# Performance work log

Measured on AMD Instinct MI355X. Metric: run time of the kernel, lower is better.

## Reference

```python
"""One inference step (DEPTH layers) of a hybrid chunk-causal streaming encoder.

Per layer: h = RMSNorm(x); ONE combined input projection h @ w_in whose columns are split among
  * head group A (Conformer convolution module, 512 channels): GLU -> causal depthwise conv (width 31)
    -> LayerNorm over channels -> swish
  * head group B (differential attention, 4 heads, q/k head dim 64 per map, value dim 128):
    softmax(q1 k1^T + bias) - lambda * softmax(q2 k2^T + bias) over the block-causal chunk mask,
    T5 relative-position bias (32 buckets, table shared by all layers), per-head RMSNorm * (1 - lambda_init)
  outputs concatenated over groups -> ONE output projection -> residual add;
then h2 = RMSNorm(x); PEER product-key single-neuron expert retrieval (16384 experts, 8 heads, top-16)
-> residual add. A final RMSNorm closes the trunk.

Inputs:
  x_prompt   (BATCH, SEQ, D_MODEL)            first SEQ frames of BATCH new streams (positions 0..SEQ-1)
  x_sample   (DEC_BATCH, DEC_SEQ, D_MODEL)    next frames of DEC_BATCH running streams (positions PAST_LEN..)
  cache_k    (DEPTH, DEC_BATCH, PAST_LEN, N_HEADS, 2, HEAD_DIM)  cached k1/k2 rows
  cache_v    (DEPTH, DEC_BATCH, PAST_LEN, N_HEADS, V_DIM)        cached value rows
  state_conv (DEPTH, DEC_BATCH, CONV_WIDTH-1, C_CONV)            last GLU outputs feeding the depthwise conv
  + weights.
Returns the tuple
  (y_prompt  (BATCH, SEQ, D_MODEL),
   y_sample  (DEC_BATCH, DEC_SEQ, D_MODEL),
   k_prompt  (DEPTH, BATCH, SEQ, N_HEADS, 2, HEAD_DIM),
   v_prompt  (DEPTH, BATCH, SEQ, N_HEADS, V_DIM),
   conv_prompt (DEPTH, BATCH, CONV_WIDTH-1, C_CONV),
   k_sample  (DEPTH, DEC_BATCH, DEC_SEQ, N_HEADS, 2, HEAD_DIM),
   v_sample  (DEPTH, DEC_BATCH, DEC_SEQ, N_HEADS, V_DIM),
   conv_sample (DEPTH, DEC_BATCH, CONV_WIDTH-1, C_CONV)).
"""
import math
import jax, jax.numpy as jnp
from jax import lax

D_MODEL = 1024
BATCH = 16
SEQ = 2048
DEPTH = 1
DEC_BATCH = 8
DEC_SEQ = 64
PAST_LEN = 2048

CHUNK = 64
D_MIX = D_MODEL
C_CONV = D_MIX // 2
CONV_WIDTH = 31
N_HEADS = 4
HEAD_DIM = (D_MIX - C_CONV) // (2 * N_HEADS)
V_DIM = 2 * HEAD_DIM
QK_WIDTH = N_HEADS * 2 * HEAD_DIM
ATTN_WIDTH = N_HEADS * V_DIM
D_IN = 2 * C_CONV + 2 * QK_WIDTH + ATTN_WIDTH
N_BUCKETS = 32
MAX_DISTANCE = 128
Q_BLOCK = 128
N_KEYS = 128
N_EXPERTS = N_KEYS * N_KEYS
R_HEADS = 8
TOPK = 16
D_QUERY = 256
D_HALF = D_QUERY // 2
PEER_BLOCK = 128
EPS = 1e-6
NEG = -1e30


def _lambda_init(layer):
    return 0.8 - 0.6 * math.exp(-0.3 * layer)


def _rmsnorm(x, g):
    xf = x.astype(jnp.float32)
    y = xf * lax.rsqrt(jnp.mean(xf * xf, axis=-1, keepdims=True) + EPS)
    return (y * g.astype(jnp.float32)).astype(x.dtype)


def _rel_bucket(rel):
    nb = N_BUCKETS // 2
    max_exact = nb // 2
    ret = jnp.where(rel > 0, nb, 0)
    n = jnp.abs(rel)
    nf = jnp.maximum(n, 1).astype(jnp.float32)
    large = max_exact + (jnp.log(nf / max_exact) / math.log(MAX_DISTANCE / max_exact)
                         * (nb - max_exact)).astype(jnp.int32)
    large = jnp.minimum(large, nb - 1)
    return ret + jnp.where(n < max_exact, n, large)


def _project(x, g_mix, w_in):
    B, S, _ = x.shape
    z = _rmsnorm(x, g_mix) @ w_in
    glu_in, q, k, v = jnp.split(z, [2 * C_CONV, 2 * C_CONV + QK_WIDTH, 2 * C_CONV + 2 * QK_WIDTH], axis=-1)
    a = glu_in[..., :C_CONV] * jax.nn.sigmoid(glu_in[..., C_CONV:])
    q = q.reshape(B, S, N_HEADS, 2, HEAD_DIM)
    k = k.reshape(B, S, N_HEADS, 2, HEAD_DIM)
    v = v.reshape(B, S, N_HEADS, V_DIM)
    return a, q, k, v


def _conv_branch(a, left, conv_w, conv_b, ln_g, ln_b):
    padded = jnp.concatenate([left, a], axis=1)
    y = lax.conv_general_dilated(padded, conv_w[:, None, :], window_strides=(1,), padding='VALID',
                                 dimension_numbers=('NWC', 'WIO', 'NWC'), feature_group_count=C_CONV)
    yf = (y + conv_b).astype(jnp.float32)
    mu = jnp.mean(yf, axis=-1, keepdims=True)
    var = jnp.mean((yf - mu) ** 2, axis=-1, keepdims=True)
    yn = (yf - mu) * lax.rsqrt(var + EPS) * ln_g.astype(jnp.float32) + ln_b.astype(jnp.float32)
    return jax.nn.silu(yn).astype(a.dtype), padded[:, -(CONV_WIDTH - 1):]


def _diff_attn(q, k, v, q_pos, k_pos, rel_bias, lam):
    logits = jnp.einsum('bqhmd,bkhmd->bhmqk', q, k).astype(jnp.float32) * (HEAD_DIM ** -0.5)
    bias = jnp.moveaxis(rel_bias[_rel_bucket(k_pos[None, :] - q_pos[:, None])].astype(jnp.float32), -1, 0)
    logits = logits + bias[None, :, None]
    mask = (k_pos[None, :] // CHUNK) <= (q_pos[:, None] // CHUNK)
    p = jax.nn.softmax(jnp.where(mask, logits, NEG), axis=-1)
    attn = p[:, :, 0] - lam * p[:, :, 1]
    return jnp.einsum('bhqk,bkhe->bqhe', attn.astype(v.dtype), v)


def _subln(o, g, lambda_init):
    of = o.astype(jnp.float32)
    y = of * lax.rsqrt(jnp.mean(of * of, axis=-1, keepdims=True) + EPS) * g.astype(jnp.float32)
    y = y * (1.0 - lambda_init)
    B, S = o.shape[:2]
    return y.reshape(B, S, ATTN_WIDTH).astype(o.dtype)


def _peer(h, w_query, sub_keys, peer_u, peer_v):
    B, S, D = h.shape
    T = B * S
    n_blk = -(-T // PEER_BLOCK)
    flat = jnp.pad(h.reshape(T, D), ((0, n_blk * PEER_BLOCK - T), (0, 0))).reshape(n_blk, PEER_BLOCK, D)

    def one_block(xb):
        q = (xb @ w_query).reshape(PEER_BLOCK, R_HEADS, 2, D_HALF)
        s = jnp.einsum('trpd,rpnd->trpn', q, sub_keys).astype(jnp.float32)
        s_top, i_top = lax.top_k(s, TOPK)
        cand = s_top[:, :, 0, :, None] + s_top[:, :, 1, None, :]
        cand_idx = i_top[:, :, 0, :, None] * N_KEYS + i_top[:, :, 1, None, :]
        best, pos = lax.top_k(cand.reshape(PEER_BLOCK, R_HEADS, TOPK * TOPK), TOPK)
        idx = jnp.take_along_axis(cand_idx.reshape(PEER_BLOCK, R_HEADS, TOPK * TOPK), pos, axis=-1)
        gate = jax.nn.softmax(best, axis=-1)
        act = jax.nn.gelu(jnp.einsum('trkd,td->trk', peer_u[idx], xb).astype(jnp.float32), approximate=False)
        coef = (gate * act).astype(xb.dtype)
        return jnp.einsum('trk,trkd->td', coef, peer_v[idx])

    out = lax.map(one_block, flat)
    return out.reshape(n_blk * PEER_BLOCK, D)[:T].reshape(B, S, D)


def setup_inputs(seed: int = 0) -> dict:
    key = jax.random.key(seed)
    ks = jax.random.split(key, 24)
    nrm = lambda k, shape, s: jax.random.normal(k, shape, jnp.float32) * s
    return {
        "x_prompt": nrm(ks[0], (BATCH, SEQ, D_MODEL), 1.0),
        "x_sample": nrm(ks[1], (DEC_BATCH, DEC_SEQ, D_MODEL), 1.0),
        "cache_k": nrm(ks[2], (DEPTH, DEC_BATCH, PAST_LEN, N_HEADS, 2, HEAD_DIM), 1.0),
        "cache_v": nrm(ks[3], (DEPTH, DEC_BATCH, PAST_LEN, N_HEADS, V_DIM), 1.0),
        "state_conv": nrm(ks[4], (DEPTH, DEC_BATCH, CONV_WIDTH - 1, C_CONV), 0.5),
        "g_mix": 1.0 + nrm(ks[5], (DEPTH, D_MODEL), 0.02),
        "w_in": nrm(ks[6], (DEPTH, D_MODEL, D_IN), D_MODEL ** -0.5),
        "conv_w": nrm(ks[7], (DEPTH, CONV_WIDTH, C_CONV), CONV_WIDTH ** -0.5),
        "conv_b": nrm(ks[8], (DEPTH, C_CONV), 0.02),
        "conv_ln_g": 1.0 + nrm(ks[9], (DEPTH, C_CONV), 0.02),
        "conv_ln_b": nrm(ks[10], (DEPTH, C_CONV), 0.02),
        "lambda_q1": nrm(ks[11], (DEPTH, HEAD_DIM), 0.1),
        "lambda_k1": nrm(ks[12], (DEPTH, HEAD_DIM), 0.1),
        "lambda_q2": nrm(ks[13], (DEPTH, HEAD_DIM), 0.1),
        "lambda_k2": nrm(ks[14], (DEPTH, HEAD_DIM), 0.1),
        "subln_g": 1.0 + nrm(ks[15], (DEPTH, V_DIM), 0.02),
        "rel_bias": nrm(ks[16], (N_BUCKETS, N_HEADS), 0.5),
        "w_out": nrm(ks[17], (DEPTH, D_MIX, D_MODEL), D_MIX ** -0.5),
        "g_ffn": 1.0 + nrm(ks[18], (DEPTH, D_MODEL), 0.02),
        "w_query": nrm(ks[19], (DEPTH, D_MODEL, R_HEADS * D_QUERY), D_MODEL ** -0.5),
        "sub_keys": nrm(ks[20], (DEPTH, R_HEADS, 2, N_KEYS, D_HALF), D_HALF ** -0.5),
        "peer_u": nrm(ks[21], (DEPTH, N_EXPERTS, D_MODEL), D_MODEL ** -0.5),
        "peer_v": nrm(ks[22], (DEPTH, N_EXPERTS, D_MODEL), 0.25),
        "g_final": 1.0 + nrm(ks[23], (D_MODEL,), 0.02),
    }


def reference(x_prompt, x_sample, cache_k, cache_v, state_conv, g_mix, w_in, conv_w, conv_b,
              conv_ln_g, conv_ln_b, lambda_q1, lambda_k1, lambda_q2, lambda_k2, subln_g, rel_bias,
              w_out, g_ffn, w_query, sub_keys, peer_u, peer_v, g_final):
    B, S, _ = x_prompt.shape
    Bd, Sd, _ = x_sample.shape
    past = cache_k.shape[2]
    pos_p = jnp.arange(S, dtype=jnp.int32)
    pos_s = past + jnp.arange(Sd, dtype=jnp.int32)
    pos_all = jnp.arange(past + Sd, dtype=jnp.int32)

    xp, xs = x_prompt, x_sample
    kp_l, vp_l, cp_l, ks_l, vs_l, cs_l = [], [], [], [], [], []
    for l in range(DEPTH):
        lam_init = _lambda_init(l)
        lam = (jnp.exp(jnp.sum(lambda_q1[l].astype(jnp.float32) * lambda_k1[l].astype(jnp.float32)))
               - jnp.exp(jnp.sum(lambda_q2[l].astype(jnp.float32) * lambda_k2[l].astype(jnp.float32)))
               + lam_init)

        a_p, q_p, k_p, v_p = _project(xp, g_mix[l], w_in[l])
        zero_left = jnp.zeros((B, CONV_WIDTH - 1, C_CONV), a_p.dtype)
        conv_p, tail_p = _conv_branch(a_p, zero_left, conv_w[l], conv_b[l], conv_ln_g[l], conv_ln_b[l])
        outs = []
        for start in range(0, S, Q_BLOCK):
            stop = start + Q_BLOCK
            outs.append(_diff_attn(q_p[:, start:stop], k_p[:, :stop], v_p[:, :stop],
                                   pos_p[start:stop], pos_p[:stop], rel_bias, lam))
        att_p = _subln(jnp.concatenate(outs, axis=1), subln_g[l], lam_init)
        xp = xp + jnp.concatenate([conv_p, att_p], axis=-1) @ w_out[l]
        xp = xp + _peer(_rmsnorm(xp, g_ffn[l]), w_query[l], sub_keys[l], peer_u[l], peer_v[l])

        a_s, q_s, k_s, v_s = _project(xs, g_mix[l], w_in[l])
        conv_s, tail_s = _conv_branch(a_s, state_conv[l], conv_w[l], conv_b[l], conv_ln_g[l], conv_ln_b[l])
        keys = jnp.concatenate([cache_k[l], k_s], axis=1)
        vals = jnp.concatenate([cache_v[l], v_s], axis=1)
        att_s = _subln(_diff_attn(q_s, keys, vals, pos_s, pos_all, rel_bias, lam), subln_g[l], lam_init)
        xs = xs + jnp.concatenate([conv_s, att_s], axis=-1) @ w_out[l]
        xs = xs + _peer(_rmsnorm(xs, g_ffn[l]), w_query[l], sub_keys[l], peer_u[l], peer_v[l])

        kp_l.append(k_p); vp_l.append(v_p); cp_l.append(tail_p)
        ks_l.append(k_s); vs_l.append(v_s); cs_l.append(tail_s)

    y_prompt = _rmsnorm(xp, g_final)
    y_sample = _rmsnorm(xs, g_final)
    return (y_prompt, y_sample, jnp.stack(kp_l), jnp.stack(vp_l), jnp.stack(cp_l),
            jnp.stack(ks_l), jnp.stack(vs_l), jnp.stack(cs_l))
```

## Files before the change

kernel.hip:

```cpp
#include <hip/hip_runtime.h>
#include <hip/hip_cooperative_groups.h>
#include <cstdio>
#include <cstdint>
#include <cmath>
namespace cg = cooperative_groups;
#define CE_(a, b) do { const float t_ = fmaxf(a, b); b = fminf(a, b); a = t_; } while (0)
#define SORT16_DESC(V, O) do { CE_(V[(O)+0], V[(O)+1]); CE_(V[(O)+2], V[(O)+3]); CE_(V[(O)+0], V[(O)+2]); CE_(V[(O)+1], V[(O)+3]); CE_(V[(O)+1], V[(O)+2]); CE_(V[(O)+4], V[(O)+5]); CE_(V[(O)+6], V[(O)+7]); CE_(V[(O)+4], V[(O)+6]); CE_(V[(O)+5], V[(O)+7]); CE_(V[(O)+5], V[(O)+6]); CE_(V[(O)+0], V[(O)+4]); CE_(V[(O)+2], V[(O)+6]); CE_(V[(O)+2], V[(O)+4]); CE_(V[(O)+1], V[(O)+5]); CE_(V[(O)+3], V[(O)+7]); CE_(V[(O)+3], V[(O)+5]); CE_(V[(O)+1], V[(O)+2]); CE_(V[(O)+3], V[(O)+4]); CE_(V[(O)+5], V[(O)+6]); CE_(V[(O)+8], V[(O)+9]); CE_(V[(O)+10], V[(O)+11]); CE_(V[(O)+8], V[(O)+10]); CE_(V[(O)+9], V[(O)+11]); CE_(V[(O)+9], V[(O)+10]); CE_(V[(O)+12], V[(O)+13]); CE_(V[(O)+14], V[(O)+15]); CE_(V[(O)+12], V[(O)+14]); CE_(V[(O)+13], V[(O)+15]); CE_(V[(O)+13], V[(O)+14]); CE_(V[(O)+8], V[(O)+12]); CE_(V[(O)+10], V[(O)+14]); CE_(V[(O)+10], V[(O)+12]); CE_(V[(O)+9], V[(O)+13]); CE_(V[(O)+11], V[(O)+15]); CE_(V[(O)+11], V[(O)+13]); CE_(V[(O)+9], V[(O)+10]); CE_(V[(O)+11], V[(O)+12]); CE_(V[(O)+13], V[(O)+14]); CE_(V[(O)+0], V[(O)+8]); CE_(V[(O)+4], V[(O)+12]); CE_(V[(O)+4], V[(O)+8]); CE_(V[(O)+2], V[(O)+10]); CE_(V[(O)+6], V[(O)+14]); CE_(V[(O)+6], V[(O)+10]); CE_(V[(O)+2], V[(O)+4]); CE_(V[(O)+6], V[(O)+8]); CE_(V[(O)+10], V[(O)+12]); CE_(V[(O)+1], V[(O)+9]); CE_(V[(O)+5], V[(O)+13]); CE_(V[(O)+5], V[(O)+9]); CE_(V[(O)+3], V[(O)+11]); CE_(V[(O)+7], V[(O)+15]); CE_(V[(O)+7], V[(O)+11]); CE_(V[(O)+3], V[(O)+5]); CE_(V[(O)+7], V[(O)+9]); CE_(V[(O)+11], V[(O)+13]); CE_(V[(O)+1], V[(O)+2]); CE_(V[(O)+3], V[(O)+4]); CE_(V[(O)+5], V[(O)+6]); CE_(V[(O)+7], V[(O)+8]); CE_(V[(O)+9], V[(O)+10]); CE_(V[(O)+11], V[(O)+12]); CE_(V[(O)+13], V[(O)+14]); } while (0)
#define BITONIC16_DESC(V, O) do { CE_(V[(O)+0], V[(O)+8]); CE_(V[(O)+1], V[(O)+9]); CE_(V[(O)+2], V[(O)+10]); CE_(V[(O)+3], V[(O)+11]); CE_(V[(O)+4], V[(O)+12]); CE_(V[(O)+5], V[(O)+13]); CE_(V[(O)+6], V[(O)+14]); CE_(V[(O)+7], V[(O)+15]); CE_(V[(O)+0], V[(O)+4]); CE_(V[(O)+1], V[(O)+5]); CE_(V[(O)+2], V[(O)+6]); CE_(V[(O)+3], V[(O)+7]); CE_(V[(O)+8], V[(O)+12]); CE_(V[(O)+9], V[(O)+13]); CE_(V[(O)+10], V[(O)+14]); CE_(V[(O)+11], V[(O)+15]); CE_(V[(O)+0], V[(O)+2]); CE_(V[(O)+1], V[(O)+3]); CE_(V[(O)+4], V[(O)+6]); CE_(V[(O)+5], V[(O)+7]); CE_(V[(O)+8], V[(O)+10]); CE_(V[(O)+9], V[(O)+11]); CE_(V[(O)+12], V[(O)+14]); CE_(V[(O)+13], V[(O)+15]); CE_(V[(O)+0], V[(O)+1]); CE_(V[(O)+2], V[(O)+3]); CE_(V[(O)+4], V[(O)+5]); CE_(V[(O)+6], V[(O)+7]); CE_(V[(O)+8], V[(O)+9]); CE_(V[(O)+10], V[(O)+11]); CE_(V[(O)+12], V[(O)+13]); CE_(V[(O)+14], V[(O)+15]); } while (0)
namespace pg8 {
#define PG8_LAS __attribute__((address_space(3)))
typedef unsigned short bf16_t;
typedef short bf16x8 __attribute__((ext_vector_type(8)));
typedef float f32x4 __attribute__((ext_vector_type(4)));
typedef unsigned u32x4 __attribute__((ext_vector_type(4)));
constexpr int BM = 256, BK = 64, HALF = 128, HTB = HALF * BK * 2  , STAGE_BYTES = 8 * HTB, NXCD = 8, WGM = 8;

__host__ __device__ __forceinline__ int lds_byte(int r, int c) { const int st = (r >> 4) * 2 + (c >> 5), rr = r & 15, cc = c & 31, ob = rr * 64 + cc * 2; return st * 1024 + (ob ^ (((ob >> 9) & 1) << 5)); }
__host__ __device__ __forceinline__ void stage_rc(int b, int& R, int& C) { const int st = b / 1024, sb = b % 1024, swz = sb ^ (((sb >> 9) & 1) << 5); R = (st >> 1) * 16 + swz / 64; C = (st & 1) * 32 + (swz % 64) / 2; }
__host__ __device__ __forceinline__ int perm32(int rho) { const int n = rho >> 4, i = rho & 15; return 8 * (i >> 2) + 4 * n + (i & 3); }

struct Unit { int pm, pn; };
struct Gemm { const bf16_t* A; const bf16_t* Bt; int M, N, K; };

struct StaticOrder {
// ... 340 lines not shown
                    long toff = -1;
                    if (row < NP) { const int s = row & 2047; if (s >= 2018) toff = OUT_CONVP + ((long)(row >> 11) * 30 + (s - 2018)) * 512; }
                    else { const int rr = row - NP; const int i = rr & 63; if (i >= 34) toff = OUT_CONVS + ((long)(rr >> 6) * 30 + (i - 34)) * 512; }
                    const int c = 128 * pn + 32 * wc + 8 * fq;
                    f32x4 a[2];
#pragma unroll
                    for (int n = 0; n < 2; ++n) {
                        const f32x4 x = acc[ai][0][m][n], g = acc[ai][1][m][n];
#pragma unroll
                        for (int j = 0; j < 4; ++j) a[n][j] = x[j] / (1.f + __expf(-g[j]));
                    }
                    u32x4 w; w.x = cvt_pk_bf16(a[0][0], a[0][1]); w.y = cvt_pk_bf16(a[0][2], a[0][3]); w.z = cvt_pk_bf16(a[1][0], a[1][1]); w.w = cvt_pk_bf16(a[1][2], a[1][3]);
                    *(u32x4*)(A + (size_t)row * 512 + c) = w;
                    if (toff >= 0) { *(f32x4*)(out + toff + c) = a[0]; *(f32x4*)(out + toff + c + 4) = a[1]; }
                }
        } else {
            const int sec = (pn - 4) >> 1, colbase = ((pn - 4) & 1) * 256;
#pragma unroll
            for (int ai = 0; ai < 2; ++ai)
#pragma unroll
                for (int m = 0; m < 4; ++m) {
                    const int row = row0 + ai * HALF + m * 16;
                    const bool isp = row < NP; const int rr = row - NP;
                    bf16_t* bdst; float* fdst;
                    if (sec == 0) { bdst = Q + (size_t)row * 512; fdst = nullptr; }
                    else if (sec == 1) { bdst = isp ? KP + (size_t)row * 512 : KS + ((size_t)(rr >> 6) * SKV + 2048 + (rr & 63)) * 512; fdst = isp ? out + OUT_KP + (size_t)row * 512 : out + OUT_KS + (size_t)rr * 512; }
                    else { bdst = isp ? VP + (size_t)row * 512 : VS + ((size_t)(rr >> 6) * SKV + 2048 + (rr & 63)) * 512; fdst = isp ? out + OUT_VP + (size_t)row * 512 : out + OUT_VS + (size_t)rr * 512; }
#pragma unroll
                    for (int bj = 0; bj < 2; ++bj) {
                        const int col = colbase + 128 * bj + 32 * wc + 8 * fq;
                        const f32x4 v0 = acc[ai][bj][m][0], v1 = acc[ai][bj][m][1];
                        if (sec == 0) { const f32x4 s0 = v0 * QSCALE, s1 = v1 * QSCALE; u32x4 w; w.x = cvt_pk_bf16(s0[0], s0[1]); w.y = cvt_pk_bf16(s0[2], s0[3]); w.z = cvt_pk_bf16(s1[0], s1[1]); w.w = cvt_pk_bf16(s1[2], s1[3]); *(u32x4*)(bdst + col) = w; }
                        else { u32x4 w; w.x = cvt_pk_bf16(v0[0], v0[1]); w.y = cvt_pk_bf16(v0[2], v0[3]); w.z = cvt_pk_bf16(v1[0], v1[1]); w.w = cvt_pk_bf16(v1[2], v1[3]); *(u32x4*)(bdst + col) = w;
                               *(f32x4*)(fdst + col) = v0; *(f32x4*)(fdst + col + 4) = v1; }
                    }
                }
        }
    }
};
struct EpiRes {
    static constexpr bool PERM = true, AFTER_DRAIN = false;
    const float* xp; const float* xs; float* out; bf16_t* xg; const float* gff; float* ssq;
    __device__ __forceinline__ void operator()(const f32x4 (&acc)[2][2][4][2], const Unit& u, int wr, int wc, int fr, int fq) const {
        const int row0 = u.pm * BM + wr * 64 + fr;
        f32x4 gg[2][2];
#pragma unroll
        for (int bj = 0; bj < 2; ++bj)
#pragma unroll
            for (int n = 0; n < 2; ++n) gg[bj][n] = *(const f32x4*)(gff + u.pn * BM + 128 * bj + 32 * wc + 8 * fq + 4 * n);
#pragma unroll
        for (int ai = 0; ai < 2; ++ai)
#pragma unroll
            for (int m = 0; m < 4; ++m) {
                const int row = row0 + ai * HALF + m * 16;
                const float* xr = row < NP ? xp + (size_t)row * DM : xs + (size_t)(row - NP) * DM;
                float* orow = out + (size_t)row * DM; bf16_t* grow = xg + (size_t)row * DM;
                float sq = 0.f;
#pragma unroll
                for (int bj = 0; bj < 2; ++bj) {
                    const int col = u.pn * BM + 128 * bj + 32 * wc + 8 * fq;
                    const f32x4 v0 = *(const f32x4*)(xr + col) + acc[ai][bj][m][0], v1 = *(const f32x4*)(xr + col + 4) + acc[ai][bj][m][1];
                    *(f32x4*)(orow + col) = v0; *(f32x4*)(orow + col + 4) = v1;
                    const f32x4 h0 = v0 * gg[bj][0], h1 = v1 * gg[bj][1];
                    u32x4 w; w.x = cvt_pk_bf16(h0[0], h0[1]); w.y = cvt_pk_bf16(h0[2], h0[3]); w.z = cvt_pk_bf16(h1[0], h1[1]); w.w = cvt_pk_bf16(h1[2], h1[3]);
                    *(u32x4*)(grow + col) = w;
                    sq += ((v0[0] * v0[0] + v0[1] * v0[1]) + (v0[2] * v0[2] + v0[3] * v0[3])) + ((v1[0] * v1[0] + v1[1] * v1[1]) + (v1[2] * v1[2] + v1[3] * v1[3]));
                }
// ... 50 lines not shown
template <bool SLICED> __device__ __forceinline__ void cvt_row_fp8(const float* src, unsigned char* dst_base, int row, float* scale_out, int lane) {
    const f32x4* xr = (const f32x4*)src + lane;
    f32x4 v[4]; float am = 0.f;
#pragma unroll
    for (int j = 0; j < 4; ++j) { v[j] = xr[64 * j]; am = fmaxf(am, fmaxf(fmaxf(fabsf(v[j][0]), fabsf(v[j][1])), fmaxf(fabsf(v[j][2]), fabsf(v[j][3])))); }
#pragma unroll
    for (int o = 1; o < 64; o <<= 1) am = fmaxf(am, __shfl_xor(am, o));
    const float sc = am > 0.f ? am * (1.f / 448.f) : 1.f, inv = 1.f / sc;
#pragma unroll
    for (int j = 0; j < 4; ++j) {
        const int eb = 256 * j + 4 * lane;
        int w = __builtin_amdgcn_cvt_pk_fp8_f32(v[j][0] * inv, v[j][1] * inv, 0, false);
        w = __builtin_amdgcn_cvt_pk_fp8_f32(v[j][2] * inv, v[j][3] * inv, w, true);
        if (SLICED) *(int*)(dst_base + ((size_t)(eb >> 7) * 16384 + row) * 128 + (eb & 127)) = w;
        else *(int*)(dst_base + (size_t)row * DM + 16 * ((eb & 511) >> 3) + (eb & 7) + (eb >= 512 ? 8 : 0)) = w;
    }
    if (lane == 0) *scale_out = sc;
}

__device__ __forceinline__ void rms_row2_bf16(const float* xa, const float* xb, const float* g, bf16_t* oa, bf16_t* ob, int lane) {
    const f32x4* ra = (const f32x4*)xa + lane; const f32x4* rb = (const f32x4*)xb + lane; const f32x4* gr = (const f32x4*)g + lane;
    f32x4 va[4], vb[4]; float sa = 0.f, sb = 0.f;
#pragma unroll
    for (int j = 0; j < 4; ++j) { va[j] = ra[64 * j]; vb[j] = rb[64 * j]; }
#pragma unroll
    for (int j = 0; j < 4; ++j) { sa += (va[j][0] * va[j][0] + va[j][1] * va[j][1]) + (va[j][2] * va[j][2] + va[j][3] * va[j][3]); sb += (vb[j][0] * vb[j][0] + vb[j][1] * vb[j][1]) + (vb[j][2] * vb[j][2] + vb[j][3] * vb[j][3]); }
    const float ra_ = 1.f / sqrtf(wave_total(sa) * (1.f / DM) + EPS), rb_ = 1.f / sqrtf(wave_total(sb) * (1.f / DM) + EPS);
    u32x2* o8a = (u32x2*)oa + lane; u32x2* o8b = (u32x2*)ob + lane;
#pragma unroll
    for (int j = 0; j < 4; ++j) { const f32x4 gg = gr[64 * j];
        u32x2 w; w.x = cvtpk(va[j][0] * ra_ * gg[0], va[j][1] * ra_ * gg[1]); w.y = cvtpk(va[j][2] * ra_ * gg[2], va[j][3] * ra_ * gg[3]); o8a[64 * j] = w;
        u32x2 z; z.x = cvtpk(vb[j][0] * rb_ * gg[0], vb[j][1] * rb_ * gg[1]); z.y = cvtpk(vb[j][2] * rb_ * gg[2], vb[j][3] * rb_ * gg[3]); o8b[64 * j] = z; }
}
__device__ __forceinline__ void phase0(const Params& p, LAS unsigned char* lds, int tid, int lane, int wave) {
    const int gw = blockIdx.x * 8 + wave, NGW = gridDim.x * 8;
    LAS float* scr = (LAS float*)(lds + wave * 16384);
    bf16_t* WINT = (bf16_t*)(p.ws + WS_WINT);
    constexpr int I_IN = 16 * (DIN / 32);
    for (int it = gw; it < I_IN; it += NGW) transpose_item<true>(p.in[6], 1024, DIN, WINT, scr, it, lane);
    bf16_t* H = (bf16_t*)(p.ws + WS_H);
    for (int m = gw; m < NT; m += 2 * NGW) {
        const int m2 = m + NGW < NT ? m + NGW : m;
        const float* xr = m < NP ? p.in[0] + (size_t)m * DM : p.in[1] + (size_t)(m - NP) * DM;
        const float* xr2 = m2 < NP ? p.in[0] + (size_t)m2 * DM : p.in[1] + (size_t)(m2 - NP) * DM;
        rms_row2_bf16(xr, xr2, p.in[5], H + (size_t)m * DM, H + (size_t)m2 * DM, lane);
    }
}
__device__ __forceinline__ void prep_late(const Params& p, LAS unsigned char* lds, int tid, int lane, int wave, int rank, int nparts) {
    const int gw = rank * 8 + wave, NGW = nparts * 8;
    LAS float* scr = (LAS float*)(lds + wave * 16384);
    const size_t gt = (size_t)rank * 512 + tid, ngt = (size_t)nparts * 512;
    cvt_cache(p.in[2], (bf16_t*)(p.ws + WS_KS), gt, ngt);
    cvt_cache(p.in[3], (bf16_t*)(p.ws + WS_VS), gt, ngt);
    bf16_t* WOUTT = (bf16_t*)(p.ws + WS_WOUTT); bf16_t* WQT = (bf16_t*)(p.ws + WS_WQT);
    constexpr int I_OUT = 16 * (1024 / 32), I_Q = 16 * (2048 / 32);
    for (int it = gw; it < I_OUT + I_Q; it += NGW) {
        if (it < I_OUT) transpose_item<false>(p.in[17], 1024, 1024, WOUTT, scr, it, lane);
        else transpose_item<false>(p.in[19], 1024, 2048, WQT, scr, it - I_OUT, lane);
    }
    cvt_stream(p.in[20], (bf16_t*)(p.ws + WS_SK), (size_t)16 * 128 * 128 / 8, gt, ngt);
    for (int r = gw; r < 2 * 16384; r += NGW) {
        const int tb = r >> 14, e = r & 16383;
        if (tb) cvt_row_fp8<true>(p.in[22] + (size_t)e * DM, p.ws + WS_PV8, e, (float*)(p.ws + WS_SCV) + e, lane);
        else cvt_row_fp8<true>(p.in[21] + (size_t)e * DM, p.ws + WS_PU8, e, (float*)(p.ws + WS_SCU) + e, lane);
    }
}

namespace att {
constexpr int KPITCH = 272, VPITCH = 320;
constexpr int L_KV = 0, KV_BYTES = 64 * KPITCH + 64 * VPITCH  , L_X = 0  , L_BIAS = BIAS_OFF, L_CA = 0  , L_CW = 94 * 1024  ;
static_assert(4 * 4096 * 4 <= 2 * KV_BYTES && 2 * KV_BYTES <= L_CW && L_CW + 31 * 1024 <= RING_BYTES, "attention LDS map");

__device__ __forceinline__ int rel_bucket(int rel) {
    const int ret = rel > 0 ? 16 : 0; const int n = rel < 0 ? -rel : rel; int v;
    if (n < 8) v = n; else if (n < 12) v = 8; else if (n < 16) v = 9; else if (n < 23) v = 10; else if (n < 32) v = 11;
    else if (n < 46) v = 12; else if (n < 64) v = 13; else if (n < 91) v = 14; else v = 15;
    return ret + v;
}
typedef short v4i16_t __attribute__((ext_vector_type(4)));
__device__ __forceinline__ s16x4 vtr(const LAS unsigned char* p) { return __builtin_bit_cast(s16x4, __builtin_amdgcn_ds_read_tr16_b64_v4i16((LAS v4i16_t*)p)); }
__device__ __forceinline__ f32x16 mfma32(bf16x8 a, bf16x8 b, f32x16 c) { return __builtin_amdgcn_mfma_f32_32x32x16_bf16(a, b, c, 0, 0, 0); }

__device__ __forceinline__ void attn_unit(const Params& p, LAS unsigned char* lds, int kind, int bb, int h, int qblk, float lam, int tid, int lane, int wid) {
    const bf16_t* Q = (const bf16_t*)(p.ws + WS_Q);
    const bf16_t* Kb = kind == 0 ? (const bf16_t*)(p.ws + WS_KP) + (size_t)bb * 2048 * 512 + h * 128 : (const bf16_t*)(p.ws + WS_KS) + (size_t)bb * SKV * 512 + h * 128;
    const bf16_t* Vb = kind == 0 ? (const bf16_t*)(p.ws + WS_VP) + (size_t)bb * 2048 * 512 + h * 128 : (const bf16_t*)(p.ws + WS_VS) + (size_t)bb * SKV * 512 + h * 128;
    bf16_t* MIX = (bf16_t*)(p.ws + WS_MIX);
    const int qrow0 = kind == 0 ? bb * 2048 + qblk * 128 : NP + bb * 64;
    const int qpos0 = kind == 0 ? qblk * 128 : 2048;
    const int ntiles = kind == 0 ? 2 * qblk + 2 : 33;
    const int rg = wid & 3, map = wid >> 2, r32 = lane & 31, hi = lane >> 5;
    const bool active = kind == 0 ? true : (rg < 2);
    const int cw = kind == 0 ? 2 * qblk + (rg >> 1) : 32;
    const int qw0 = qpos0 + 32 * rg;
    const int qabs = qw0 + r32;

    bf16x8 qf[4];
// ... 234 lines not shown
        const bf16_t* bp = Bt + (size_t)(cb * 64 + fr) * 1024 + 8 * fq;
#pragma unroll 8
        for (int k0 = 0; k0 < 1024; k0 += 32) {
            const bf16x8 a0 = *(const bf16x8*)(ap + k0);
            bf16x8 b[4];
#pragma unroll
            for (int n = 0; n < 4; ++n) b[n] = *(const bf16x8*)(bp + (size_t)n * 16 * 1024 + k0);
#pragma unroll
            for (int n = 0; n < 4; ++n) acc[n] = __builtin_amdgcn_mfma_f32_16x16x32_bf16(b[n], a0, acc[n], 0, 0, 0);
        }
        epi(rb * 16 + fr, cb, fq, acc);
    }
}

__device__ __forceinline__ void phase3b(const Params& p, int lane, int wave) {
    const int gw = blockIdx.x * 8 + wave, NGW = gridDim.x * 8;
    bf16_t* H2 = (bf16_t*)(p.ws + WS_H2);
    for (int m = gw; m < NT; m += 2 * NGW) { const int m2 = m + NGW < NT ? m + NGW : m; rms_row2_bf16(p.out + (size_t)m * DM, p.out + (size_t)m2 * DM, p.in[18], H2 + (size_t)m * DM, H2 + (size_t)m2 * DM, lane); }
}

constexpr int P4B_KPITCH = 272, P4B_K_BYTES = 128 * P4B_KPITCH, P4B_Q_BYTES = 32 * P4B_KPITCH;
static_assert(P4B_K_BYTES + 8 * P4B_Q_BYTES <= RING_BYTES, "P4b LDS map");
__device__ __forceinline__ void phase4b(const Params& p, LAS unsigned char* lds, int tid, int lane, int wave) {
    const bf16_t* QP = (const bf16_t*)(p.ws + WS_QP); const bf16_t* SK = (const bf16_t*)(p.ws + WS_SK);
    float* TK = (float*)(p.ws + WS_TK);
    const int r32 = lane & 31, hi = lane >> 5;
    const int G = gridDim.x;
    for (int rp = blockIdx.x & 15; rp < 16; rp += (G < 16 ? G : 16)) {
        const int nbr = (G - rp + 15) >> 4, member = (int)blockIdx.x >> 4;
        __syncthreads();
        for (int c = tid; c < 128 * 16; c += 512) { const int row = c >> 4, ch = c & 15; *(LAS u32x4*)(lds + row * P4B_KPITCH + ch * 16) = *(const u32x4*)(SK + ((size_t)rp * 128 + row) * 128 + ch * 8); }
        __syncthreads();
        LAS unsigned char* qs = lds + P4B_K_BYTES + wave * P4B_Q_BYTES;
        for (int tg = member * 8 + wave; tg < NT / 32; tg += nbr * 8) {
            const int t0 = tg * 32;
#pragma unroll
            for (int i = 0; i < 8; ++i) { const int row = 4 * i + (lane >> 4), ch = lane & 15; *(LAS u32x4*)(qs + row * P4B_KPITCH + ch * 16) = *(const u32x4*)(QP + (size_t)(t0 + row) * 2048 + rp * 128 + ch * 8); }
            bf16x8 qf[8];
#pragma unroll
            for (int s = 0; s < 8; ++s) qf[s] = *(const LAS bf16x8*)(qs + r32 * P4B_KPITCH + (2 * s + hi) * 16);
            float v[64];
#pragma unroll
            for (int mt = 0; mt < 4; ++mt) {
                f32x16 S;
#pragma unroll
                for (int r = 0; r < 16; ++r) S[r] = 0.f;
                const LAS unsigned char* kp = lds + (32 * mt + r32) * P4B_KPITCH + hi * 16;
#pragma unroll
                for (int s = 0; s < 8; ++s) S = att::mfma32(*(const LAS bf16x8*)(kp + s * 32), qf[s], S);
#pragma unroll
                for (int r = 0; r < 16; ++r) { const int n = 32 * mt + (r & 3) + 8 * (r >> 2) + 4 * hi; v[mt * 16 + r] = __uint_as_float((__float_as_uint(S[r]) & ~127u) | (unsigned)(127 - n)); }
            }
            SORT16_DESC(v, 0); SORT16_DESC(v, 16); SORT16_DESC(v, 32); SORT16_DESC(v, 48);
#pragma unroll
            for (int i = 0; i < 16; ++i) { v[i] = fmaxf(v[i], v[31 - i]); v[32 + i] = fmaxf(v[32 + i], v[63 - i]); }
            BITONIC16_DESC(v, 0); BITONIC16_DESC(v, 32);
#pragma unroll
            for (int i = 0; i < 16; ++i) v[i] = fmaxf(v[i], v[47 - i]);
            BITONIC16_DESC(v, 0);
            float w[16];
#pragma unroll
            for (int i = 0; i < 16; ++i) w[i] = fmaxf(v[i], __shfl_xor(v[15 - i], 32));
            BITONIC16_DESC(w, 0);
            if (hi == 0) {
                f32x4* dst = (f32x4*)(TK + ((size_t)(t0 + r32) * 16 + rp) * 16);
#pragma unroll
                for (int q = 0; q < 4; ++q) dst[q] = (f32x4){w[4 * q], w[4 * q + 1], w[4 * q + 2], w[4 * q + 3]};
            }
        }
    }
// ... 58 lines not shown
        int* io = IDX + (size_t)tok * 128 + r * 16; float* go = GATE + (size_t)tok * 128 + r * 16;
#pragma unroll
        for (int k = 0; k < 16; ++k) { io[k] = bid[k]; go[k] = e[k] * rinv; }
    }
}

__device__ __forceinline__ float gelu_erf(float x) { return 0.5f * x * (1.f + erff(x * 0.70710678118654752f)); }
__device__ __forceinline__ void fp8x16_to_f32(const u32x4 q, float (&f)[16]) {
    const f32x2 c0 = __builtin_amdgcn_cvt_pk_f32_fp8(q.x, false), c1 = __builtin_amdgcn_cvt_pk_f32_fp8(q.x, true), c2 = __builtin_amdgcn_cvt_pk_f32_fp8(q.y, false), c3 = __builtin_amdgcn_cvt_pk_f32_fp8(q.y, true);
    const f32x2 c4 = __builtin_amdgcn_cvt_pk_f32_fp8(q.z, false), c5 = __builtin_amdgcn_cvt_pk_f32_fp8(q.z, true), c6 = __builtin_amdgcn_cvt_pk_f32_fp8(q.w, false), c7 = __builtin_amdgcn_cvt_pk_f32_fp8(q.w, true);
    f[0] = c0.x; f[1] = c0.y; f[2] = c1.x; f[3] = c1.y; f[4] = c2.x; f[5] = c2.y; f[6] = c3.x; f[7] = c3.y;
    f[8] = c4.x; f[9] = c4.y; f[10] = c5.x; f[11] = c5.y; f[12] = c6.x; f[13] = c6.y; f[14] = c7.x; f[15] = c7.y;
}
__device__ __forceinline__ void slice_group(int& x, int& gwx, int& nwx, int wave) {
    x = blockIdx.x & 7; const int nbx = ((int)gridDim.x - x + 7) >> 3; gwx = ((int)blockIdx.x >> 3) * 8 + wave; nwx = nbx * 8;
}
__device__ __forceinline__ void phase5u(const Params& p, LAS unsigned char* lds, int lane, int wave) {
    int x, gwx, nwx; slice_group(x, gwx, nwx, wave);
    const unsigned char* PU8 = p.ws + WS_PU8 + (size_t)x * 16384 * 128;
    const bf16_t* H2 = (const bf16_t*)(p.ws + WS_XG) + 128 * x;
    const int* IDX = (const int*)(p.ws + WS_IDX); float* PACT = (float*)(p.ws + WS_PACT) + (size_t)x * NT * 128;
    LAS int* l_idx = (LAS int*)(lds + wave * 512);
    const int g = lane >> 3, sub = lane & 7;
    const unsigned char* rowp = PU8 + sub * 16;
    int r_idxA = 0, r_idxB = 0;
    u32x4 hA0, hA1, hB0, hB1; hA0 = hA1 = hB0 = hB1 = (u32x4){0u, 0u, 0u, 0u};
    u32x4 qA[16], qB[16];
#define P5U_LOADIDX(T) do { if ((T) < NT) { r_idxA = IDX[(size_t)(T) * 128 + lane]; r_idxB = IDX[(size_t)(T) * 128 + 64 + lane]; } } while (0)
#define P5U_ISSUE(Q, H0, H1, T) do { if ((T) < NT) { l_idx[lane] = r_idxA; l_idx[64 + lane] = r_idxB; \
        H0 = *(const u32x4*)(H2 + (size_t)(T) * DM + 16 * sub); H1 = *(const u32x4*)(H2 + (size_t)(T) * DM + 16 * sub + 8); \
        _Pragma("unroll") for (int q_ = 0; q_ < 4; ++q_) { const u32x4 iv = *(const LAS u32x4*)(l_idx + 16 * g + 4 * q_); \
            Q[4 * q_] = *(const u32x4*)(rowp + (size_t)iv.x * 128); Q[4 * q_ + 1] = *(const u32x4*)(rowp + (size_t)iv.y * 128); \
            Q[4 * q_ + 2] = *(const u32x4*)(rowp + (size_t)iv.z * 128); Q[4 * q_ + 3] = *(const u32x4*)(rowp + (size_t)iv.w * 128); } } } while (0)
#define P5U_COMPUTE(Q, H0, H1, T) do { \
        f32x2 hf[8]; \
        hf[0] = (f32x2){bflo(H0.x), bfhi(H0.x)}; hf[1] = (f32x2){bflo(H0.y), bfhi(H0.y)}; hf[2] = (f32x2){bflo(H0.z), bfhi(H0.z)}; hf[3] = (f32x2){bflo(H0.w), bfhi(H0.w)}; \
        hf[4] = (f32x2){bflo(H1.x), bfhi(H1.x)}; hf[5] = (f32x2){bflo(H1.y), bfhi(H1.y)}; hf[6] = (f32x2){bflo(H1.z), bfhi(H1.z)}; hf[7] = (f32x2){bflo(H1.w), bfhi(H1.w)}; \
        float resA = 0.f, resB = 0.f; \
        _Pragma("unroll") for (int i = 0; i < 16; ++i) { \
            f32x2 s2 = __builtin_amdgcn_cvt_pk_f32_fp8(Q[i].x, false) * hf[0]; \
            s2 = __builtin_elementwise_fma(__builtin_amdgcn_cvt_pk_f32_fp8(Q[i].x, true), hf[1], s2); \
            s2 = __builtin_elementwise_fma(__builtin_amdgcn_cvt_pk_f32_fp8(Q[i].y, false), hf[2], s2); \
            s2 = __builtin_elementwise_fma(__builtin_amdgcn_cvt_pk_f32_fp8(Q[i].y, true), hf[3], s2); \
            s2 = __builtin_elementwise_fma(__builtin_amdgcn_cvt_pk_f32_fp8(Q[i].z, false), hf[4], s2); \
            s2 = __builtin_elementwise_fma(__builtin_amdgcn_cvt_pk_f32_fp8(Q[i].z, true), hf[5], s2); \
            s2 = __builtin_elementwise_fma(__builtin_amdgcn_cvt_pk_f32_fp8(Q[i].w, false), hf[6], s2); \
            s2 = __builtin_elementwise_fma(__builtin_amdgcn_cvt_pk_f32_fp8(Q[i].w, true), hf[7], s2); \
            float sr = s2.x + s2.y; \
            DPP_ADD(sr, 0xB1); DPP_ADD(sr, 0x4E); DPP_ADD(sr, 0x141); \
            if (i < 8) resA = (sub == i) ? sr : resA; else resB = (sub == i - 8) ? sr : resB; } \
        PACT[(size_t)(T) * 128 + 16 * g + sub] = resA; PACT[(size_t)(T) * 128 + 16 * g + 8 + sub] = resB; } while (0)
    int tok = gwx;
    P5U_LOADIDX(tok);
    P5U_ISSUE(qA, hA0, hA1, tok);
    P5U_LOADIDX(tok + nwx);
    for (; tok < NT; tok += 2 * nwx) {
        P5U_ISSUE(qB, hB0, hB1, tok + nwx);
        P5U_LOADIDX(tok + 2 * nwx);
        P5U_COMPUTE(qA, hA0, hA1, tok);
        if (tok + nwx >= NT) break;
        P5U_ISSUE(qA, hA0, hA1, tok + 2 * nwx);
        P5U_LOADIDX(tok + 3 * nwx);
        P5U_COMPUTE(qB, hB0, hB1, tok + nwx);
    }
#undef P5U_LOADIDX
#undef P5U_ISSUE
#undef P5U_COMPUTE
}
__device__ __forceinline__ void phase5c(const Params& p, int tid) {
    const float* PACT = (const float*)(p.ws + WS_PACT); const float* SCU = (const float*)(p.ws + WS_SCU); const float* SCV = (const float*)(p.ws + WS_SCV);
    const int* IDX = (const int*)(p.ws + WS_IDX); const float* GATE = (const float*)(p.ws + WS_GATE); float* COEF = (float*)(p.ws + WS_COEF); const float* RSTD = (const float*)(p.ws + WS_RSTD);
    const size_t n = (size_t)NT * 128, n4 = n / 4, stride = (size_t)gridDim.x * 512;
    for (size_t i0 = (size_t)blockIdx.x * 512 + tid; i0 < n4; i0 += 2 * stride) {
        f32x4 a[2], g[2]; u32x4 e[2]; f32x4 pa[2][8]; float rs[2];
#pragma unroll
        for (int u = 0; u < 2; ++u) {
            const size_t it = (i0 + u * stride < n4 ? i0 + u * stride : i0) * 4;
#pragma unroll
            for (int xx = 0; xx < 8; ++xx) pa[u][xx] = *(const f32x4*)(PACT + (size_t)xx * n + it);
            e[u] = *(const u32x4*)(IDX + it); g[u] = *(const f32x4*)(GATE + it); rs[u] = RSTD[it >> 7];
        }
        float su[2][4], sv[2][4];
#pragma unroll
        for (int u = 0; u < 2; ++u)
#pragma unroll
            for (int j = 0; j < 4; ++j) { su[u][j] = SCU[e[u][j]]; sv[u][j] = SCV[e[u][j]]; }
#pragma unroll
        for (int u = 0; u < 2; ++u) {
            a[u] = ((pa[u][0] + pa[u][1]) + (pa[u][2] + pa[u][3])) + ((pa[u][4] + pa[u][5]) + (pa[u][6] + pa[u][7]));
            f32x4 c;
#pragma unroll
            for (int j = 0; j < 4; ++j) c[j] = g[u][j] * gelu_erf(a[u][j] * (rs[u] * su[u][j])) * sv[u][j];
            if (i0 + u * stride < n4) *(f32x4*)(COEF + (i0 + u * stride) * 4) = c;
        }
    }
}

constexpr int P5V_LDS_PER_WAVE = 1024 + 8 * 136 * 4;
__device__ __forceinline__ void phase5v(const Params& p, LAS unsigned char* lds, int lane, int wave) {
    int x, gwx, nwx; slice_group(x, gwx, nwx, wave);
// ... 29 lines not shown
        _Pragma("unroll") for (int gg = 0; gg < 8; ++gg) { s1 += red[gg * 136 + lane]; s2_ += red[gg * 136 + 64 + lane]; } \
        { float* xr_ = p.out + (size_t)(T) * DM + 128 * x; xr_[c1] = s1; xr_[c1 + 8] = s2_; } } while (0)
    int tok = gwx;
    P5V_LOADIDX(tok);
    P5V_ISSUE(qA, cfA, xA0, xA1, tok);
    P5V_LOADIDX(tok + nwx);
    for (; tok < NT; tok += 2 * nwx) {
        P5V_ISSUE(qB, cfB, xB0, xB1, tok + nwx);
        P5V_LOADIDX(tok + 2 * nwx);
        P5V_COMPUTE(qA, cfA, xA0, xA1, tok);
        if (tok + nwx >= NT) break;
        P5V_ISSUE(qA, cfA, xA0, xA1, tok + 2 * nwx);
        P5V_LOADIDX(tok + 3 * nwx);
        P5V_COMPUTE(qB, cfB, xB0, xB1, tok + nwx);
    }
#undef P5V_LOADIDX
#undef P5V_ISSUE
#undef P5V_COMPUTE
}

__device__ __forceinline__ void phase6(const Params& p, int lane, int wave) {
    const int gw = blockIdx.x * 8 + wave, NGW = gridDim.x * 8;
    const f32x4* gr = (const f32x4*)p.in[23] + lane;
    for (int m = gw; m < NT; m += 2 * NGW) {
        const bool two = m + NGW < NT;
        f32x4* xa = (f32x4*)(p.out + (size_t)m * DM) + lane; f32x4* xb = (f32x4*)(p.out + (size_t)(two ? m + NGW : m) * DM) + lane;
        f32x4 va[4], vb[4]; float sa = 0.f, sb = 0.f;
#pragma unroll
        for (int j = 0; j < 4; ++j) { va[j] = xa[64 * j]; vb[j] = xb[64 * j]; }
#pragma unroll
        for (int j = 0; j < 4; ++j) { sa += (va[j][0] * va[j][0] + va[j][1] * va[j][1]) + (va[j][2] * va[j][2] + va[j][3] * va[j][3]); sb += (vb[j][0] * vb[j][0] + vb[j][1] * vb[j][1]) + (vb[j][2] * vb[j][2] + vb[j][3] * vb[j][3]); }
        const float ra_ = 1.f / sqrtf(wave_total(sa) * (1.f / DM) + EPS), rb_ = 1.f / sqrtf(wave_total(sb) * (1.f / DM) + EPS);
#pragma unroll
        for (int j = 0; j < 4; ++j) { const f32x4 gg = gr[64 * j]; xa[64 * j] = va[j] * ra_ * gg; if (two) xb[64 * j] = vb[j] * rb_ * gg; }
    }
}

__global__ void __launch_bounds__(512, 2) fwd_megakernel(Params p) {
    extern __shared__ __attribute__((aligned(16))) unsigned char lds_raw[];
    LAS unsigned char* lds = (LAS unsigned char*)lds_raw;
    const int tid0 = threadIdx.x, wave = __builtin_amdgcn_readfirstlane(tid0 >> 6);
#define PHASE_IDS() int tid = tid0; asm volatile("" : "+v"(tid)); const int lane = tid & 63; (void)lane
    const int G = gridDim.x;
    volatile LAS unsigned* MISC = (volatile LAS unsigned*)(lds + MISC_OFF);
    if (tid0 < 32) MISC[tid0] = 0u;
    __syncthreads();
    XcdBarrier bar = xcd_barrier_post((unsigned*)(p.ws + WS_CTL) + 4096, MISC + 8);
#define GSYNC() xcd_barrier(bar)

#ifndef RPT_MASK
#define RPT_MASK 0
#endif
#if RPT_MASK
#define RPT(bit) for (int rpt_ = 0; rpt_ < (((RPT_MASK) >> (bit)) & 1) + 1; ++rpt_)
#else
#define RPT(bit) if (constexpr int rpt_ = 0; true)
#endif
    RPT(0) { PHASE_IDS(); phase0(p, lds, tid, lane, wave); GSYNC(); }
    RPT(1) {
        PHASE_IDS();
        pg8::Gemm g{(const bf16_t*)(p.ws + WS_H), (const bf16_t*)(p.ws + WS_WINT), NT, DIN, 1024};
        pg8::StaticOrder S; S.init(NT, DIN, G, (int)blockIdx.x);
        pg8::EpiProj E{(bf16_t*)(p.ws + WS_A), (bf16_t*)(p.ws + WS_Q), (bf16_t*)(p.ws + WS_KP), (bf16_t*)(p.ws + WS_VP), (bf16_t*)(p.ws + WS_KS), (bf16_t*)(p.ws + WS_VS), p.out};
        pg8::gemm_phase<pg8::EpiProj, pg8::StaticOrder, true, true>(lds, g, S, E);
        {
            const int nwg = (NT / 256) * (DIN / 256), rem = nwg % G, c = (int)blockIdx.x;
            if (rem == 0) prep_late(p, lds, tid, lane, wave, c, G);
// ... 81 lines not shown
```

Before: 1.674 ms.

## Quantize PEER U-weights and hidden to int8 with sdot4, add nontemporal stores and query prefetch

PEER expert U weights are now quantized to per-row int8 instead of fp8. The per-token hidden vector is quantized to int8 on the fly, and the gathered dot products use integer sdot4 with DPP reductions, then get rescaled. Separately, the fp32 K/V output stores and the final RMSNorm stores become nontemporal, and the product-key query tiles are register-prefetched one iteration ahead. The int8 activation quantization changes numerics and could affect top-k accuracy, and the prefetch adds register pressure.

```diff
diff --git a/kernel.hip b/kernel.hip
--- a/kernel.hip
+++ b/kernel.hip
@@ -396,7 +396,7 @@
                         const f32x4 v0 = acc[ai][bj][m][0], v1 = acc[ai][bj][m][1];
                         if (sec == 0) { const f32x4 s0 = v0 * QSCALE, s1 = v1 * QSCALE; u32x4 w; w.x = cvt_pk_bf16(s0[0], s0[1]); w.y = cvt_pk_bf16(s0[2], s0[3]); w.z = cvt_pk_bf16(s1[0], s1[1]); w.w = cvt_pk_bf16(s1[2], s1[3]); *(u32x4*)(bdst + col) = w; }
                         else { u32x4 w; w.x = cvt_pk_bf16(v0[0], v0[1]); w.y = cvt_pk_bf16(v0[2], v0[3]); w.z = cvt_pk_bf16(v1[0], v1[1]); w.w = cvt_pk_bf16(v1[2], v1[3]); *(u32x4*)(bdst + col) = w;
-                               *(f32x4*)(fdst + col) = v0; *(f32x4*)(fdst + col + 4) = v1; }
+                               __builtin_nontemporal_store(v0, (f32x4*)(fdst + col)); __builtin_nontemporal_store(v1, (f32x4*)(fdst + col + 4)); }
                     }
                 }
         }
@@ -513,6 +513,23 @@
         u32x2 w; w.x = cvtpk(va[j][0] * ra_ * gg[0], va[j][1] * ra_ * gg[1]); w.y = cvtpk(va[j][2] * ra_ * gg[2], va[j][3] * ra_ * gg[3]); o8a[64 * j] = w;
         u32x2 z; z.x = cvtpk(vb[j][0] * rb_ * gg[0], vb[j][1] * rb_ * gg[1]); z.y = cvtpk(vb[j][2] * rb_ * gg[2], vb[j][3] * rb_ * gg[3]); o8b[64 * j] = z; }
 }
+__device__ __forceinline__ void cvt_row_i8(const float* src, unsigned char* dst_base, int row, float* scale_out, int lane) {
+    const f32x4* xr = (const f32x4*)src + lane;
+    f32x4 v[4]; float am = 0.f;
+#pragma unroll
+    for (int j = 0; j < 4; ++j) { v[j] = xr[64 * j]; am = fmaxf(am, fmaxf(fmaxf(fabsf(v[j][0]), fabsf(v[j][1])), fmaxf(fabsf(v[j][2]), fabsf(v[j][3])))); }
+#pragma unroll
+    for (int o = 1; o < 64; o <<= 1) am = fmaxf(am, __shfl_xor(am, o));
+    const float sc = am > 0.f ? am * (1.f / 127.f) : 1.f, inv = 1.f / sc;
+#pragma unroll
+    for (int j = 0; j < 4; ++j) {
+        const int eb = 256 * j + 4 * lane;
+        const int q0 = __float2int_rn(v[j][0] * inv), q1 = __float2int_rn(v[j][1] * inv), q2 = __float2int_rn(v[j][2] * inv), q3 = __float2int_rn(v[j][3] * inv);
+        const unsigned w = (unsigned)(q0 & 255) | ((unsigned)(q1 & 255) << 8) | ((unsigned)(q2 & 255) << 16) | ((unsigned)(q3 & 255) << 24);
+        *(unsigned*)(dst_base + ((size_t)(eb >> 7) * 16384 + row) * 128 + (eb & 127)) = w;
+    }
+    if (lane == 0) *scale_out = sc;
+}
 __device__ __forceinline__ void phase0(const Params& p, LAS unsigned char* lds, int tid, int lane, int wave) {
     const int gw = blockIdx.x * 8 + wave, NGW = gridDim.x * 8;
     LAS float* scr = (LAS float*)(lds + wave * 16384);
@@ -543,7 +560,7 @@
     for (int r = gw; r < 2 * 16384; r += NGW) {
         const int tb = r >> 14, e = r & 16383;
         if (tb) cvt_row_fp8<true>(p.in[22] + (size_t)e * DM, p.ws + WS_PV8, e, (float*)(p.ws + WS_SCV) + e, lane);
-        else cvt_row_fp8<true>(p.in[21] + (size_t)e * DM, p.ws + WS_PU8, e, (float*)(p.ws + WS_SCU) + e, lane);
+        else cvt_row_i8(p.in[21] + (size_t)e * DM, p.ws + WS_PU8, e, (float*)(p.ws + WS_SCU) + e, lane);
     }
 }
 
@@ -844,10 +861,19 @@
         for (int c = tid; c < 128 * 16; c += 512) { const int row = c >> 4, ch = c & 15; *(LAS u32x4*)(lds + row * P4B_KPITCH + ch * 16) = *(const u32x4*)(SK + ((size_t)rp * 128 + row) * 128 + ch * 8); }
         __syncthreads();
         LAS unsigned char* qs = lds + P4B_K_BYTES + wave * P4B_Q_BYTES;
+        u32x4 qn[8];
+        { const int tg0 = member * 8 + wave;
+          if (tg0 < NT / 32) {
+#pragma unroll
+            for (int i = 0; i < 8; ++i) { const int row = 4 * i + (lane >> 4), ch = lane & 15; qn[i] = *(const u32x4*)(QP + (size_t)(tg0 * 32 + row) * 2048 + rp * 128 + ch * 8); } } }
         for (int tg = member * 8 + wave; tg < NT / 32; tg += nbr * 8) {
             const int t0 = tg * 32;
 #pragma unroll
-            for (int i = 0; i < 8; ++i) { const int row = 4 * i + (lane >> 4), ch = lane & 15; *(LAS u32x4*)(qs + row * P4B_KPITCH + ch * 16) = *(const u32x4*)(QP + (size_t)(t0 + row) * 2048 + rp * 128 + ch * 8); }
+            for (int i = 0; i < 8; ++i) { const int row = 4 * i + (lane >> 4), ch = lane & 15; *(LAS u32x4*)(qs + row * P4B_KPITCH + ch * 16) = qn[i]; }
+            { const int tgn = tg + nbr * 8;
+              if (tgn < NT / 32) {
+#pragma unroll
+                for (int i = 0; i < 8; ++i) { const int row = 4 * i + (lane >> 4), ch = lane & 15; qn[i] = *(const u32x4*)(QP + (size_t)(tgn * 32 + row) * 2048 + rp * 128 + ch * 8); } } }
             bf16x8 qf[8];
 #pragma unroll
             for (int s = 0; s < 8; ++s) qf[s] = *(const LAS bf16x8*)(qs + r32 * P4B_KPITCH + (2 * s + hi) * 16);
@@ -972,24 +998,27 @@
         _Pragma("unroll") for (int q_ = 0; q_ < 4; ++q_) { const u32x4 iv = *(const LAS u32x4*)(l_idx + 16 * g + 4 * q_); \
             Q[4 * q_] = *(const u32x4*)(rowp + (size_t)iv.x * 128); Q[4 * q_ + 1] = *(const u32x4*)(rowp + (size_t)iv.y * 128); \
             Q[4 * q_ + 2] = *(const u32x4*)(rowp + (size_t)iv.z * 128); Q[4 * q_ + 3] = *(const u32x4*)(rowp + (size_t)iv.w * 128); } } } while (0)
+#define IDPP_ADD(v, ctrl) v += __builtin_amdgcn_update_dpp(0, v, ctrl, 0xf, 0xf, true)
+#define FDPP_MAX(v, ctrl) v = fmaxf(v, __builtin_bit_cast(float, __builtin_amdgcn_update_dpp(0, __builtin_bit_cast(int, v), ctrl, 0xf, 0xf, true)))
 #define P5U_COMPUTE(Q, H0, H1, T) do { \
-        f32x2 hf[8]; \
-        hf[0] = (f32x2){bflo(H0.x), bfhi(H0.x)}; hf[1] = (f32x2){bflo(H0.y), bfhi(H0.y)}; hf[2] = (f32x2){bflo(H0.z), bfhi(H0.z)}; hf[3] = (f32x2){bflo(H0.w), bfhi(H0.w)}; \
-        hf[4] = (f32x2){bflo(H1.x), bfhi(H1.x)}; hf[5] = (f32x2){bflo(H1.y), bfhi(H1.y)}; hf[6] = (f32x2){bflo(H1.z), bfhi(H1.z)}; hf[7] = (f32x2){bflo(H1.w), bfhi(H1.w)}; \
-        float resA = 0.f, resB = 0.f; \
+        float hf[16]; \
+        hf[0] = bflo(H0.x); hf[1] = bfhi(H0.x); hf[2] = bflo(H0.y); hf[3] = bfhi(H0.y); hf[4] = bflo(H0.z); hf[5] = bfhi(H0.z); hf[6] = bflo(H0.w); hf[7] = bfhi(H0.w); \
+        hf[8] = bflo(H1.x); hf[9] = bfhi(H1.x); hf[10] = bflo(H1.y); hf[11] = bfhi(H1.y); hf[12] = bflo(H1.z); hf[13] = bfhi(H1.z); hf[14] = bflo(H1.w); hf[15] = bfhi(H1.w); \
+        float am = 0.f; \
+        _Pragma("unroll") for (int j = 0; j < 16; ++j) am = fmaxf(am, fabsf(hf[j])); \
+        FDPP_MAX(am, 0xB1); FDPP_MAX(am, 0x4E); FDPP_MAX(am, 0x141);              \
+        const float sh = am > 0.f ? am * (1.f / 127.f) : 1.f, ih = 1.f / sh; \
+        int hq[4]; \
+        _Pragma("unroll") for (int w_ = 0; w_ < 4; ++w_) { \
+            const int q0 = __float2int_rn(hf[4 * w_] * ih), q1 = __float2int_rn(hf[4 * w_ + 1] * ih), q2 = __float2int_rn(hf[4 * w_ + 2] * ih), q3 = __float2int_rn(hf[4 * w_ + 3] * ih); \
+            hq[w_] = (int)((unsigned)(q0 & 255) | ((unsigned)(q1 & 255) << 8) | ((unsigned)(q2 & 255) << 16) | ((unsigned)(q3 & 255) << 24)); } \
+        int resA = 0, resB = 0; \
         _Pragma("unroll") for (int i = 0; i < 16; ++i) { \
-            f32x2 s2 = __builtin_amdgcn_cvt_pk_f32_fp8(Q[i].x, false) * hf[0]; \
-            s2 = __builtin_elementwise_fma(__builtin_amdgcn_cvt_pk_f32_fp8(Q[i].x, true), hf[1], s2); \
-            s2 = __builtin_elementwise_fma(__builtin_amdgcn_cvt_pk_f32_fp8(Q[i].y, false), hf[2], s2); \
-            s2 = __builtin_elementwise_fma(__builtin_amdgcn_cvt_pk_f32_fp8(Q[i].y, true), hf[3], s2); \
-            s2 = __builtin_elementwise_fma(__builtin_amdgcn_cvt_pk_f32_fp8(Q[i].z, false), hf[4], s2); \
-            s2 = __builtin_elementwise_fma(__builtin_amdgcn_cvt_pk_f32_fp8(Q[i].z, true), hf[5], s2); \
-            s2 = __builtin_elementwise_fma(__builtin_amdgcn_cvt_pk_f32_fp8(Q[i].w, false), hf[6], s2); \
-            s2 = __builtin_elementwise_fma(__builtin_amdgcn_cvt_pk_f32_fp8(Q[i].w, true), hf[7], s2); \
-            float sr = s2.x + s2.y; \
-            DPP_ADD(sr, 0xB1); DPP_ADD(sr, 0x4E); DPP_ADD(sr, 0x141); \
-            if (i < 8) resA = (sub == i) ? sr : resA; else resB = (sub == i - 8) ? sr : resB; } \
-        PACT[(size_t)(T) * 128 + 16 * g + sub] = resA; PACT[(size_t)(T) * 128 + 16 * g + 8 + sub] = resB; } while (0)
+            int d = __builtin_amdgcn_sdot4((int)Q[i].x, hq[0], 0, false); d = __builtin_amdgcn_sdot4((int)Q[i].y, hq[1], d, false); \
+            d = __builtin_amdgcn_sdot4((int)Q[i].z, hq[2], d, false); d = __builtin_amdgcn_sdot4((int)Q[i].w, hq[3], d, false); \
+            IDPP_ADD(d, 0xB1); IDPP_ADD(d, 0x4E); IDPP_ADD(d, 0x141); \
+            if (i < 8) resA = (sub == i) ? d : resA; else resB = (sub == i - 8) ? d : resB; } \
+        PACT[(size_t)(T) * 128 + 16 * g + sub] = (float)resA * sh; PACT[(size_t)(T) * 128 + 16 * g + 8 + sub] = (float)resB * sh; } while (0)
     int tok = gwx;
     P5U_LOADIDX(tok);
     P5U_ISSUE(qA, hA0, hA1, tok);
@@ -1006,6 +1035,8 @@
 #undef P5U_LOADIDX
 #undef P5U_ISSUE
 #undef P5U_COMPUTE
+#undef IDPP_ADD
+#undef FDPP_MAX
 }
 __device__ __forceinline__ void phase5c(const Params& p, int tid) {
     const float* PACT = (const float*)(p.ws + WS_PACT); const float* SCU = (const float*)(p.ws + WS_SCU); const float* SCV = (const float*)(p.ws + WS_SCV);
@@ -1101,7 +1132,7 @@
         for (int j = 0; j < 4; ++j) { sa += (va[j][0] * va[j][0] + va[j][1] * va[j][1]) + (va[j][2] * va[j][2] + va[j][3] * va[j][3]); sb += (vb[j][0] * vb[j][0] + vb[j][1] * vb[j][1]) + (vb[j][2] * vb[j][2] + vb[j][3] * vb[j][3]); }
         const float ra_ = 1.f / sqrtf(wave_total(sa) * (1.f / DM) + EPS), rb_ = 1.f / sqrtf(wave_total(sb) * (1.f / DM) + EPS);
 #pragma unroll
-        for (int j = 0; j < 4; ++j) { const f32x4 gg = gr[64 * j]; xa[64 * j] = va[j] * ra_ * gg; if (two) xb[64 * j] = vb[j] * rb_ * gg; }
+        for (int j = 0; j < 4; ++j) { const f32x4 gg = gr[64 * j]; __builtin_nontemporal_store(va[j] * ra_ * gg, xa + 64 * j); if (two) __builtin_nontemporal_store(vb[j] * rb_ * gg, xb + 64 * j); }
     }
 }
 
```

New measurement: 1.635 ms. 2.3% less time.
